# Performance work log

Measured on AMD Instinct MI355X. Metric: run time of the kernel, lower is better.

Reference implementation:

```python
import math
import jax
import jax.numpy as jnp
from jax import lax
import numpy as np


D_MODEL = 1024
BATCH = 8
SEQ = 4096
DEPTH = 2

GRID_W = 64
CTX_LEN = 256
EPS = 1e-6
ROPE_BASE = 10000.0

BR_WIDTH = D_MODEL // 2
A_DK = 128
A_DV = 128
A_HEADS = BR_WIDTH // A_DK
A_WIDTH = A_HEADS * A_DV
A_CONV = 5
A_CHUNK = 64
B_HD = 64
B_Q_HEADS = BR_WIDTH // B_HD
B_KV_HEADS = B_Q_HEADS // 4
B_WIDTH = B_Q_HEADS * B_HD
WINDOW = 128
B_BLOCK = 128
C_HD = 128
C_HEADS = BR_WIDTH // C_HD
C_WIDTH = C_HEADS * C_HD
C_CHUNK = 64
N_BRANCH = 3

SPLIT_SIZES = (3 * A_WIDTH, A_WIDTH, 2 * A_HEADS, 2 * A_HEADS,
               B_Q_HEADS * B_HD, 2 * B_KV_HEADS * B_HD, B_WIDTH,
               3 * C_WIDTH, C_WIDTH, N_BRANCH * D_MODEL)
SPLIT_POINTS = tuple(int(v) for v in np.cumsum(SPLIT_SIZES)[:-1])
IN_WIDTH = int(sum(SPLIT_SIZES))


def rms_norm(x, w):
    xf = x.astype(jnp.float32)
    y = xf * lax.rsqrt(jnp.mean(xf * xf, axis=-1, keepdims=True) + EPS)
    return (y * w.astype(jnp.float32)).astype(x.dtype)


def l2_normalize(x):
    xf = x.astype(jnp.float32)
    return xf * lax.rsqrt(jnp.sum(xf * xf, axis=-1, keepdims=True) + EPS)


def to_heads(x, h):
    b, t, _ = x.shape
    return x.reshape(b, t, h, -1).transpose(0, 2, 1, 3)


def from_heads(x):
    b, h, t, d = x.shape
    return x.transpose(0, 2, 1, 3).reshape(b, t, h * d)


def flip_t(a):
    return jnp.flip(a, axis=2)


def rope_angles(pos, n_freq):
    inv = ROPE_BASE ** (-jnp.arange(n_freq, dtype=jnp.float32) / n_freq)
    return pos[:, None] * inv[None, :]


def apply_rot(x, ang):
    x1, x2 = jnp.split(x, 2, axis=-1)
    cos = jnp.cos(ang).astype(x.dtype)
    sin = jnp.sin(ang).astype(x.dtype)
    return jnp.concatenate([x1 * cos - x2 * sin, x1 * sin + x2 * cos], axis=-1)


def apply_axial(x, ang_r, ang_c):
    half = x.shape[-1] // 2
    return jnp.concatenate([apply_rot(x[..., :half], ang_r), apply_rot(x[..., half:], ang_c)], axis=-1)


def short_conv(x, w):
    k = w.shape[0]
    p = k // 2
    return lax.conv_general_dilated(x, w[:, None, :].astype(x.dtype), window_strides=(1,),
                                    padding=[(p, p)], dimension_numbers=('NWC', 'WIO', 'NWC'),
                                    feature_group_count=x.shape[-1])


def gated_delta_chunk(q, k, v, g, beta, s0):
    b, h, t, dk = q.shape
    dv = v.shape[-1]
    c = A_CHUNK
    n = t // c
    q = q.reshape(b, h, n, c, dk)
    k = k.reshape(b, h, n, c, dk)
    v = v.reshape(b, h, n, c, dv)
    g = jnp.cumsum(g.reshape(b, h, n, c), axis=-1)
    beta = beta.reshape(b, h, n, c)
    incl = jnp.tril(jnp.ones((c, c), dtype=bool))
    strict = jnp.tril(jnp.ones((c, c), dtype=bool), -1)
    decay = jnp.exp(jnp.where(incl, g[..., :, None] - g[..., None, :], -jnp.inf))
    kb = k * beta[..., None]
    lmat = jnp.where(strict, jnp.einsum('bhnid,bhnjd->bhnij', kb, k) * decay, 0.0)
    eye = jnp.eye(c, dtype=jnp.float32)
    tinv = lax.linalg.triangular_solve(lmat + eye, jnp.broadcast_to(eye, lmat.shape),
                                       left_side=True, lower=True)
    u = jnp.einsum('bhnij,bhnjd->bhnid', tinv, v * beta[..., None])
    w = jnp.einsum('bhnij,bhnjd->bhnid', tinv, kb * jnp.exp(g)[..., None])
    qk = jnp.einsum('bhnid,bhnjd->bhnij', q, k) * decay
    q_dec = q * jnp.exp(g)[..., None]
    g_last = g[..., -1]
    k_tail = k * jnp.exp(g_last[..., None] - g)[..., None]

    def step(state, inp):
        u_n, w_n, qk_n, qd_n, kt_n, gl_n = inp
        v_new = u_n - jnp.einsum('bhcd,bhde->bhce', w_n, state)
        o_n = jnp.einsum('bhcd,bhde->bhce', qd_n, state) + jnp.einsum('bhij,bhje->bhie', qk_n, v_new)
        state = state * jnp.exp(gl_n)[..., None, None] + jnp.einsum('bhcd,bhce->bhde', kt_n, v_new)
        return state, o_n

    mv = lambda a: jnp.moveaxis(a, 2, 0)
    s_fin, o = lax.scan(step, s0, (mv(u), mv(w), mv(qk), mv(q_dec), mv(k_tail), mv(g_last)))
    return jnp.moveaxis(o, 0, 2).reshape(b, h, t, dv), s_fin


def delta_prep(qkv, b_raw, a_raw, conv_w, a_log, dt_bias):
    qkv = jax.nn.silu(short_conv(qkv, conv_w))
    q, k, v = jnp.split(qkv, 3, axis=-1)
    q = l2_normalize(to_heads(q, A_HEADS)) * (A_DK ** -0.5)
    k = l2_normalize(to_heads(k, A_HEADS))
    v = to_heads(v, A_HEADS).astype(jnp.float32)
    beta = jax.nn.sigmoid(b_raw.astype(jnp.float32)).transpose(0, 2, 1)
    g = -jnp.exp(a_log.astype(jnp.float32))[None, :, None] * jax.nn.softplus(
        (a_raw.astype(jnp.float32) + dt_bias.astype(jnp.float32)).transpose(0, 2, 1))
    return q, k, v, beta, g


def bidir_delta(q, k, v, beta, g, s0_f, s0_b):
    h = A_HEADS
    o_f, s_f = gated_delta_chunk(q, k, v, g[:, :h], beta[:, :h], s0_f)
    o_b, s_b = gated_delta_chunk(flip_t(q), flip_t(k), flip_t(v), flip_t(g[:, h:]), flip_t(beta[:, h:]), s0_b)
    return o_f + flip_t(o_b), s_f, s_b


def gated_head_rmsnorm(o, z, w):
    o = o * lax.rsqrt(jnp.mean(o * o, axis=-1, keepdims=True) + EPS) * w.astype(jnp.float32)
    return (from_heads(o) * jax.nn.silu(z.astype(jnp.float32))).astype(z.dtype)


def window_attention(q, k, v, k_ctx, v_ctx, sink):
    b, t, hq, dh = q.shape
    hkv = k.shape[2]
    grp = hq // hkv
    blk = B_BLOCK
    nb = t // blk
    l = k_ctx.shape[1]
    scale = dh ** -0.5
    qb = q.reshape(b, nb, blk, hkv, grp, dh)
    pad = ((0, 0), (blk, blk), (0, 0), (0, 0))
    kp = jnp.pad(k, pad).reshape(b, nb + 2, blk, hkv, dh)
    vp = jnp.pad(v, pad).reshape(b, nb + 2, blk, hkv, dh)
    kw = jnp.concatenate([kp[:, :-2], kp[:, 1:-1], kp[:, 2:]], axis=2)
    vw = jnp.concatenate([vp[:, :-2], vp[:, 1:-1], vp[:, 2:]], axis=2)
    s_win = jnp.einsum('bnqhgd,bnkhd->bnhgqk', qb, kw).astype(jnp.float32) * scale
    s_ctx = jnp.einsum('bnqhgd,blhd->bnhgql', qb, k_ctx).astype(jnp.float32) * scale
    rel = jnp.arange(3 * blk)[None, :] - blk - jnp.arange(blk)[:, None]
    kpos = jnp.arange(nb)[:, None] * blk - blk + jnp.arange(3 * blk)[None, :]
    valid = (jnp.abs(rel) <= WINDOW)[None] & ((kpos >= 0) & (kpos < t))[:, None, :]
    s_win = jnp.where(valid[None, :, None, None], s_win, -jnp.inf)
    sink_s = jnp.broadcast_to(sink.astype(jnp.float32).reshape(1, 1, hkv, grp, 1, 1), s_win.shape[:-1] + (1,))
    p = jax.nn.softmax(jnp.concatenate([sink_s, s_ctx, s_win], axis=-1), axis=-1)
    p_ctx = p[..., 1:1 + l].astype(v.dtype)
    p_win = p[..., 1 + l:].astype(v.dtype)
    o = (jnp.einsum('bnhgql,blhd->bnqhgd', p_ctx, v_ctx)
         + jnp.einsum('bnhgqk,bnkhd->bnqhgd', p_win, vw))
    return o.reshape(b, t, hq * dh)


def context_attention(q, k, v, sink):
    b, l, hq, dh = q.shape
    hkv = k.shape[2]
    grp = hq // hkv
    qg = q.reshape(b, l, hkv, grp, dh)
    s = jnp.einsum('bqhgd,bkhd->bhgqk', qg, k).astype(jnp.float32) * (dh ** -0.5)
    sink_s = jnp.broadcast_to(sink.astype(jnp.float32).reshape(1, hkv, grp, 1, 1), s.shape[:-1] + (1,))
    p = jax.nn.softmax(jnp.concatenate([sink_s, s], axis=-1), axis=-1)[..., 1:]
    o = jnp.einsum('bhgqk,bkhd->bqhgd', p.astype(v.dtype), v)
    return o.reshape(b, l, hq * dh)


def retention_chunk(q, k, v, log_gamma, s0):
    b, h, t, dk = q.shape
    dv = v.shape[-1]
    c = C_CHUNK
    n = t // c
    q = q.reshape(b, h, n, c, dk)
    k = k.reshape(b, h, n, c, dk)
    v = v.reshape(b, h, n, c, dv)
    idx = jnp.arange(c, dtype=jnp.float32)
    lg = log_gamma.astype(jnp.float32)[:, None]
    incl = jnp.tril(jnp.ones((c, c), dtype=bool))
    dmask = jnp.exp(jnp.where(incl, (idx[:, None] - idx[None, :]) * lg[:, :, None], -jnp.inf))
    o_inner = jnp.einsum('bhnij,bhnje->bhnie',
                         jnp.einsum('bhnid,bhnjd->bhnij', q, k) * dmask[None, :, None], v)
    q_dec = q * jnp.exp((idx + 1.0) * lg)[None, :, None, :, None]
    k_dec = k * jnp.exp((c - 1.0 - idx) * lg)[None, :, None, :, None]
    chunk_dec = jnp.exp(c * lg)[None, :, :, None]

    def step(state, inp):
        qd_n, kd_n, v_n = inp
        o_n = jnp.einsum('bhcd,bhde->bhce', qd_n, state)
        state = state * chunk_dec + jnp.einsum('bhcd,bhce->bhde', kd_n, v_n)
        return state, o_n

    mv = lambda a: jnp.moveaxis(a, 2, 0)
    s_fin, o_cross = lax.scan(step, s0, (mv(q_dec), mv(k_dec), mv(v)))
    o = o_inner + jnp.moveaxis(o_cross, 0, 2)
    return o.reshape(b, h, t, dv), s_fin


def retention_prep(qkv, ang):
    q, k, v = jnp.split(qkv, 3, axis=-1)
    q = to_heads(q, C_HEADS).astype(jnp.float32)
    k = to_heads(k, C_HEADS).astype(jnp.float32) * (C_HD ** -0.5)
    v = to_heads(v, C_HEADS).astype(jnp.float32)
    if ang is not None:
        q = apply_rot(q, ang)
        k = apply_rot(k, ang)
    return q, k, v


def bidir_retention(q, k, v, log_gamma, s0_f, s0_b):
    h = C_HEADS
    o_f, s_f = retention_chunk(q, k, v, log_gamma[:h], s0_f)
    o_b, s_b = retention_chunk(flip_t(q), flip_t(k), flip_t(v), log_gamma[h:], s0_b)
    return o_f + flip_t(o_b), s_f, s_b


def retention_out(o, z, w):
    mu = jnp.mean(o, axis=-1, keepdims=True)
    var = jnp.mean(jnp.square(o - mu), axis=-1, keepdims=True)
    o = from_heads((o - mu) * lax.rsqrt(var + EPS)) * w.astype(jnp.float32)
    return (o * jax.nn.silu(z.astype(jnp.float32))).astype(z.dtype)


def merge_branches(y_a, y_b, y_c, logits, w_br, w_o):
    g_a, g_b, g_c = jnp.split(jax.nn.sigmoid(logits), 3, axis=-1)
    merged = g_a * (y_a @ w_br[0]) + g_b * (y_b @ w_br[1]) + g_c * (y_c @ w_br[2])
    return merged @ w_o

# ... rest of the reference not shown
```

## Files before the change

kernel.hip:

```cpp
#ifndef CPU_EMU
#include <hip/hip_runtime.h>
#include <hip/hip_cooperative_groups.h>
#include <cstdio>
#include <cstdint>
namespace cg = cooperative_groups;
#define DEVI __device__ __forceinline__
#define HD __host__ __device__ __forceinline__
#define CFENCE() asm volatile("" ::: "memory")
#define LAUNDER(x) asm volatile("" : "+v"(x))
#define SCHEDB() __builtin_amdgcn_sched_barrier(0)
#else
#define CFENCE() do {} while (0)
#define LAUNDER(x) do {} while (0)
#define SCHEDB() do {} while (0)
#include <cstring>
#include <cmath>
#include <cstdio>
#include <cstdint>
#include <cstddef>
#define DEVI inline
#define HD inline
#endif

#ifndef CPU_EMU
// ... 620 lines not shown
    bf16x8 qf[2][2];
#pragma unroll
    for (int i = 0; i < 2; ++i)
#pragma unroll
        for (int s2 = 0; s2 < 2; ++s2) qf[i][s2] = ld8g(v.BQ + (mq0 + 16 * i + c) * 512 + hq * 64 + 32 * s2 + 8 * q);
    const int wlo = CTXQ ? 0 : (2 - blk > 0 ? 2 - blk : 0), whi = CTXQ ? 0 : (NCH_L + 2 - blk < 5 ? NCH_L + 2 - blk : 5);
    const int ntile = NCH_C + (whi - wlo);
    const int lrow = tid >> 3, lpc = tid & 7;
    auto tile_row0 = [&](int j, int& tstart) -> size_t { if (j < NCH_C) { tstart = -100000; return (size_t)ML + (size_t)b * CTXL + 64 * j; } tstart = 64 * (blk - 2 + wlo + (j - NCH_C)); return (size_t)b * SEQ + tstart; };
    U4 kr0, vr0, kr1, vr1;
    auto tload = [&](int j, U4& kr, U4& vr) { int ts; const size_t r0 = tile_row0(j, ts); const bf16_t* src = v.BKV + (r0 + lrow) * 256 + hkv * 64 + lpc * 8; kr = *(const U4*)src; vr = *(const U4*)(src + 128); };
    auto twrite = [&](int bufi, const U4& kr, const U4& vr) { LQ unsigned char* B = lds + bufi * AT_BUF; st16l(B + lrow * 144 + lpc * 16, kr); st16l(B + AT_V + lrow * 144 + lpc * 16, vr); };
    float mrun[2], lrun[2]; f32x4 ot[4][2];
    mrun[0] = mrun[1] = p.b_sink[layer * 8 + hq]; lrun[0] = lrun[1] = 1.0f;
#pragma unroll
    for (int dt = 0; dt < 4; ++dt) { ot[dt][0] = (f32x4){0.f, 0.f, 0.f, 0.f}; ot[dt][1] = (f32x4){0.f, 0.f, 0.f, 0.f}; }
    SYNC();
    tload(0, kr0, vr0); twrite(0, kr0, vr0); if (ntile > 1) tload(1, kr1, vr1);
    SYNC();
    auto tile_step = [&](int j, U4& kl, U4& vl, const U4& kw, const U4& vw) {
        LQ unsigned char* B = lds + (j & 1) * AT_BUF;
        if (j + 2 < ntile) tload(j + 2, kl, vl);
        int tstart; (void)tile_row0(j, tstart);
        f32x4 st[4][2];
#pragma unroll
        for (int kt = 0; kt < 4; ++kt) {
            const bf16x8 k0 = ld8l(B + (16 * kt + c) * 144 + (8 * q) * 2), k1 = ld8l(B + (16 * kt + c) * 144 + (32 + 8 * q) * 2);
#pragma unroll
            for (int i = 0; i < 2; ++i) { f32x4 acc = {0.f, 0.f, 0.f, 0.f}; acc = MFMA16(k0, qf[i][0], acc); acc = MFMA16(k1, qf[i][1], acc); st[kt][i] = acc * 0.125f; }
        }
        if (j >= NCH_C) {
#pragma unroll
            for (int i = 0; i < 2; ++i) { const int tq = 64 * blk + 32 * rh + 16 * i + c;
#pragma unroll
                for (int kt = 0; kt < 4; ++kt)
#pragma unroll
                    for (int r = 0; r < 4; ++r) { const int d = tstart + 16 * kt + 4 * q + r - tq; if (d > 128 || d < -128) st[kt][i][r] = -INFINITY; } }
        }
        bf16x8 pb[2][2];
#pragma unroll
        for (int i = 0; i < 2; ++i) {
            float mx = st[0][i][0];
#pragma unroll
            for (int kt = 0; kt < 4; ++kt)
#pragma unroll
                for (int r = 0; r < 4; ++r) mx = fmaxf(mx, st[kt][i][r]);
            mx = fmaxf(mx, shfl_f(mx, lane ^ 16)); mx = fmaxf(mx, shfl_f(mx, lane ^ 32));
            const float mnew = fmaxf(mrun[i], mx), alpha = FEXP(mrun[i] - mnew);
            float ls = 0.f;
#pragma unroll
            for (int kt = 0; kt < 4; ++kt)
#pragma unroll
                for (int r = 0; r < 4; ++r) { const float e = FEXP(st[kt][i][r] - mnew); st[kt][i][r] = e; ls += e; }
            ls += shfl_f(ls, lane ^ 16); ls += shfl_f(ls, lane ^ 32);
            lrun[i] = lrun[i] * alpha + ls; mrun[i] = mnew;
#pragma unroll
            for (int dt = 0; dt < 4; ++dt) ot[dt][i] = ot[dt][i] * alpha;
            pb[i][0] = packb(st[0][i], st[1][i]); pb[i][1] = packb(st[2][i], st[3][i]);
        }
#pragma unroll
        for (int dt = 0; dt < 4; ++dt)
#pragma unroll
            for (int ks = 0; ks < 2; ++ks) {
                const s16x4 lo = trread(B + AT_V + (32 * ks + 4 * q + (c >> 2)) * 144 + (16 * dt + 4 * (c & 3)) * 2);
                const s16x4 hi = trread(B + AT_V + (32 * ks + 16 + 4 * q + (c >> 2)) * 144 + (16 * dt + 4 * (c & 3)) * 2);
                bf16x8 vt; vt[0] = lo[0]; vt[1] = lo[1]; vt[2] = lo[2]; vt[3] = lo[3]; vt[4] = hi[0]; vt[5] = hi[1]; vt[6] = hi[2]; vt[7] = hi[3];
                ot[dt][0] = MFMA16(vt, pb[0][ks], ot[dt][0]); ot[dt][1] = MFMA16(vt, pb[1][ks], ot[dt][1]);
            }
        if (j + 1 < ntile) twrite((j + 1) & 1, kw, vw);
        SYNC();
    };
    for (int j = 0; j < ntile; j += 2) { tile_step(j, kr0, vr0, kr1, vr1); if (j + 1 < ntile) tile_step(j + 1, kr1, vr1, kr0, vr0); }
#pragma unroll
    for (int i = 0; i < 2; ++i) { const float il = 1.0f / lrun[i];
#pragma unroll
        for (int dt = 0; dt < 4; ++dt) { const f32x4 o4 = ot[dt][i] * il;
            unsigned long long w = (unsigned long long)pk2(o4[0], o4[1]) | ((unsigned long long)pk2(o4[2], o4[3]) << 32);
            *(unsigned long long*)((PRB ? v.PA : v.BQ) + (mq0 + 16 * i + c) * 512 + hq * 64 + 16 * dt + 4 * q) = w; } }
}
template <int PRB = 0> DEVI void phase_attn(const Ctx& cx, const Params& p, LQ unsigned char* lds, int layer) {
    const Views v = make_views(p.ws);
    const int nlat = NB * 2 * NCH_L, nctx = layer == 0 ? NB * 2 * NCH_C : 0;
    for (int item = cx.bid; item < nlat + nctx; item += cx.nblk) {
        if (item < nlat) attn_unit<false, PRB>(cx, p, v, lds, layer, item / (2 * NCH_L), (item / NCH_L) & 1, item % NCH_L);
        else { const int it = item - nlat; attn_unit<true, PRB>(cx, p, v, lds, layer, it / (2 * NCH_C), (it / NCH_C) & 1, it % NCH_C); }
    }
}

struct StG1 { bf16_t *AQKV, *BQ, *BKV, *CQKV, *HALO;
    DEVI void st8(int row, int col, const float* a) const {
        bf16_t* dst = col < 1536 ? AQKV + (size_t)row * 1536 + col : (col < 2048 ? BQ + (size_t)row * 512 + (col - 1536) : (col < 2304 ? BKV + (size_t)row * 256 + (col - 2048) : CQKV + (size_t)row * 1536 + (col - 2304)));
        const U4 w = pack8(a); *(U4*)dst = w;
        const int r64 = row & 63;
        if (col < 1536 && (r64 < 2 || r64 >= 62)) *(U4*)(HALO + ((size_t)(row >> 6) * 4 + (r64 < 2 ? r64 : r64 - 60)) * 1536 + col) = w; } };
struct StPlain { bf16_t* O; int ld;
    DEVI void st8(int row, int col, const float* a) const { *(U4*)(O + (size_t)row * ld + col) = pack8(a); } };
struct StMerge { const bf16_t* L; bf16_t* MRG; int br;
    DEVI void st8(int row, int col, const float* a) const {
        float lg[8], o[8]; unpack8(*(const U4*)(L + (size_t)row * NMG + br * 1024 + col), lg);
        if (br) unpack8(*(const U4*)(MRG + (size_t)row * DM + col), o); else { for (int e = 0; e < 8; ++e) o[e] = 0.f; }
        for (int e = 0; e < 8; ++e) o[e] += sigmoidf_(lg[e]) * a[e];
        *(U4*)(MRG + (size_t)row * DM + col) = pack8(o); }
    static constexpr bool HAS_LD = true;
    DEVI void ld8(int row, int col, U4& x0, U4& x1) const { x0 = *(const U4*)(L + (size_t)row * NMG + br * 1024 + col); if (br) x1 = *(const U4*)(MRG + (size_t)row * DM + col); else x1 = U4{0u, 0u, 0u, 0u}; }
    DEVI void fin8(int row, int col, const float* a, const U4& x0, const U4& x1) const {
        float lg[8], o[8]; unpack8(x0, lg); unpack8(x1, o);
        for (int e = 0; e < 8; ++e) o[e] += a[e] / (1.0f + FEXP(-lg[e]));
        *(U4*)(MRG + (size_t)row * DM + col) = pack8(o); } };
struct StMerge3 { const bf16_t* L; bf16_t* MRG;
    DEVI void st8(int row, int col, const float* a) const { const int br = col >> 10; StMerge{L, MRG, br}.st8(row - br * MT, col & 1023, a); }
    DEVI void ld8(int row, int col, U4& x0, U4& x1) const { const int br = col >> 10, r = row - br * MT, c = col & 1023; x0 = *(const U4*)(L + (size_t)r * NMG + br * 1024 + c); if (br) x1 = *(const U4*)(MRG + (size_t)r * DM + c); else x1 = U4{0u, 0u, 0u, 0u}; }
    DEVI void fin8(int row, int col, const float* a, const U4& x0, const U4& x1) const { const int br = col >> 10; StMerge{L, MRG, br}.fin8(row - br * MT, col & 1023, a, x0, x1); } };
struct StResid { const float *xlat, *xctx; float *olat, *octx; const float* mod;
    DEVI void st4(int row, int col, const float* a) const {
        const float* xi = row < ML ? xlat + (size_t)row * DM + col : xctx + (size_t)(row - ML) * DM + col;
        float* xo = row < ML ? olat + (size_t)row * DM + col : octx + (size_t)(row - ML) * DM + col;
        const int b = row < ML ? row / SEQ : NB; const float* g = mod + (size_t)b * 3072 + 2048 + col;
        for (int e = 0; e < 4; ++e) xo[e] = xi[e] + g[e] * a[e]; }
    DEVI f32x4 ldx(int row, int col) const { return ldg4(row < ML ? xlat + (size_t)row * DM + col : xctx + (size_t)(row - ML) * DM + col); }
    DEVI f32x4 ldgate(int row, int col) const { const int b = row < ML ? row / SEQ : NB; return ldg4(mod + (size_t)b * 3072 + 2048 + col); }
    DEVI void fin4(int row, int col, const f32x4& acc, const f32x4& x, const f32x4& g) const { stg4(row < ML ? olat + (size_t)row * DM + col : octx + (size_t)(row - ML) * DM + col, x + g * acc); } };

#ifndef CPU_EMU
namespace pg8 {
#define PG8_LAS __attribute__((address_space(3)))
typedef short bf16x8 __attribute__((ext_vector_type(8)));
typedef float f32x4 __attribute__((ext_vector_type(4)));
constexpr int BM = 256, BK = 64, HALF = 128, HTB = HALF * BK * 2, STAGE_BYTES = 8 * HTB, NXCD = 8, WGM = 8;
__host__ __device__ __forceinline__ int lds_byte(int r, int c) { const int st = (r >> 4) * 2 + (c >> 5), rr = r & 15, cc = c & 31, ob = rr * 64 + cc * 2; return st * 1024 + (ob ^ (((ob >> 9) & 1) << 5)); }
__host__ __device__ __forceinline__ void stage_rc(int b, int& R, int& C) { const int st = b / 1024, sb = b % 1024, swz = sb ^ (((sb >> 9) & 1) << 5); R = (st >> 1) * 16 + swz / 64; C = (st & 1) * 32 + (swz % 64) / 2; }
__host__ __device__ __forceinline__ int perm32(int rho) { const int n = rho >> 4, i = rho & 15; return 8 * (i >> 2) + 4 * n + (i & 3); }
struct Unit { int pm, pn; };
struct Gemm { const bf16_t* A; const bf16_t* Bt; int M, N, K; };
struct StaticOrder {
    int nM, nN, nwg, G, c;
    __host__ __device__ void init(int M, int N, int G_, int c_) { nM = M / BM; nN = N / BM; nwg = nM * nN; G = G_; c = c_; }
    __host__ __device__ bool next(int i, Unit& u) const {
        const long L = (long)i * G + c; if (L >= nwg) return false;
        int wgid = (int)L; { const int q = nwg / NXCD, r = nwg % NXCD, xcd = wgid % NXCD, off = wgid / NXCD; wgid = (xcd < r ? xcd * (q + 1) : r * (q + 1) + (xcd - r) * q) + off; }
        const int nig = WGM * nN, gid = wgid / nig, fm = gid * WGM, gsz = (nM - fm) < WGM ? (nM - fm) : WGM;
        u.pm = fm + ((wgid % nig) % gsz); u.pn = (wgid % nig) / gsz; return true;
    }
    __device__ __forceinline__ void a_ready(const Unit&) const {}
    __device__ __forceinline__ void done(const Unit&) const {}
};
struct BranchOrder {
    StaticOrder so;
    __host__ __device__ void init(int M, int G_, int c_) { so.init(M, 1024, G_, c_); }
    __host__ __device__ bool next(int i, Unit& u) const { Unit t; if (!so.next(i / 3, t)) return false; const int br = i % 3; u.pm = br * (MT / 256) + t.pm; u.pn = br * 4 + t.pn; return true; }
    __device__ __forceinline__ void a_ready(const Unit&) const {}
    __device__ __forceinline__ void done(const Unit&) const {}
};
template <class F> struct Epi8 {
    static constexpr bool PERM = true, AFTER_DRAIN = false; F f;
    __device__ __forceinline__ void operator()(const f32x4 (&acc)[2][2][4][2], const Unit& u, int wr, int wc, int fr, int fq) const {
        const int row0 = u.pm * BM + wr * 64 + fr, col0 = u.pn * BM + wc * 32 + 8 * fq;
#pragma unroll
        for (int ai = 0; ai < 2; ++ai)
#pragma unroll
            for (int m = 0; m < 4; ++m)
#pragma unroll
                for (int bj = 0; bj < 2; ++bj) { const f32x4 v0 = acc[ai][bj][m][0], v1 = acc[ai][bj][m][1];
                    const float a[8] = {v0[0], v0[1], v0[2], v0[3], v1[0], v1[1], v1[2], v1[3]};
                    f.st8(row0 + ai * HALF + m * 16, col0 + bj * HALF, a); }
    }
};
template <class F> struct Epi8L {
    static constexpr bool PERM = true, AFTER_DRAIN = false; F f;
    __device__ __forceinline__ void operator()(const f32x4 (&acc)[2][2][4][2], const Unit& u, int wr, int wc, int fr, int fq) const {
        const int row0 = u.pm * BM + wr * 64 + fr, col0 = u.pn * BM + wc * 32 + 8 * fq;
#pragma unroll
        for (int ai = 0; ai < 2; ++ai) {
            U4 x0[4][2], x1[4][2];
#pragma unroll
            for (int m = 0; m < 4; ++m)
#pragma unroll
                for (int bj = 0; bj < 2; ++bj) f.ld8(row0 + ai * HALF + m * 16, col0 + bj * HALF, x0[m][bj], x1[m][bj]);
#pragma unroll
            for (int m = 0; m < 4; ++m)
#pragma unroll
                for (int bj = 0; bj < 2; ++bj) { const f32x4 v0 = acc[ai][bj][m][0], v1 = acc[ai][bj][m][1];
                    const float a[8] = {v0[0], v0[1], v0[2], v0[3], v1[0], v1[1], v1[2], v1[3]};
                    f.fin8(row0 + ai * HALF + m * 16, col0 + bj * HALF, a, x0[m][bj], x1[m][bj]); }
        }
    }
};
struct SigTileStore { bf16_t* LT;
    __device__ __forceinline__ void st(const Unit& u, int slot, const float* a) const {
        float o[8];
#pragma unroll
        for (int e = 0; e < 8; ++e) o[e] = 1.0f / (1.0f + __expf(-a[e]));
        *(U4*)(LT + (((size_t)(u.pm * 12 + u.pn) * 8192 + slot) << 3)) = pack8(o); } };
template <class F> struct Epi8T {
    static constexpr bool PERM = true, AFTER_DRAIN = false; F f;
    __device__ __forceinline__ void operator()(const f32x4 (&acc)[2][2][4][2], const Unit& u, int wr, int wc, int fr, int fq) const {
        int wl = (wr * 4 + wc) * 64 + fq * 16 + fr; asm volatile("" : "+v"(wl));
#pragma unroll
        for (int ai = 0; ai < 2; ++ai)
#pragma unroll
            for (int m = 0; m < 4; ++m)
#pragma unroll
                for (int bj = 0; bj < 2; ++bj) { const f32x4 v0 = acc[ai][bj][m][0], v1 = acc[ai][bj][m][1];
                    const float a[8] = {v0[0], v0[1], v0[2], v0[3], v1[0], v1[1], v1[2], v1[3]};
                    f.st(u, ((ai * 4 + m) * 2 + bj) * 512 + wl, a); }
    }
};
struct MergeTile { const bf16_t* LT; bf16_t* SCR; bf16_t* MRG; };
struct Epi8M {
    static constexpr bool PERM = true, AFTER_DRAIN = false; MergeTile f;
    __device__ __forceinline__ void operator()(const f32x4 (&acc)[2][2][4][2], const Unit& u, int wr, int wc, int fr, int fq) const {
        const int br = u.pn >> 2, pm = u.pm - br * (MT / 256), pn = u.pn & 3;
        int wl = (wr * 4 + wc) * 64 + fq * 16 + fr; asm volatile("" : "+v"(wl));
        int row0 = pm * BM + wr * 64 + fr, col0 = pn * BM + wc * 32 + 8 * fq; asm volatile("" : "+v"(row0), "+v"(col0));
        const bf16_t* lt = f.LT + (((size_t)(pm * 12 + u.pn) * 8192) << 3);
#pragma unroll
        for (int ai = 0; ai < 2; ++ai) {
            U4 x0[4][2], x1[4][2];
#pragma unroll
            for (int m = 0; m < 4; ++m)
#pragma unroll
                for (int bj = 0; bj < 2; ++bj) { const int slot = ((ai * 4 + m) * 2 + bj) * 512 + wl;
                    x0[m][bj] = *(const U4*)(lt + ((size_t)slot << 3));
                    if (br) x1[m][bj] = *(const U4*)(f.SCR + ((size_t)slot << 3)); else x1[m][bj] = U4{0u, 0u, 0u, 0u}; }
#pragma unroll
            for (int m = 0; m < 4; ++m)
#pragma unroll
                for (int bj = 0; bj < 2; ++bj) { const f32x4 v0 = acc[ai][bj][m][0], v1 = acc[ai][bj][m][1];
                    const float a[8] = {v0[0], v0[1], v0[2], v0[3], v1[0], v1[1], v1[2], v1[3]};
                    float g[8], o[8]; unpack8(x0[m][bj], g); unpack8(x1[m][bj], o);
#pragma unroll
                    for (int e = 0; e < 8; ++e) o[e] += g[e] * a[e];
                    const int slot = ((ai * 4 + m) * 2 + bj) * 512 + wl;
                    if (br < 2) *(U4*)(f.SCR + ((size_t)slot << 3)) = pack8(o);
                    else *(U4*)(f.MRG + (size_t)(row0 + ai * HALF + m * 16) * DM + col0 + bj * HALF) = pack8(o); }
        }
    }
};
template <class F> struct Epi4L {
    static constexpr bool PERM = false, AFTER_DRAIN = false; F f;
    __device__ __forceinline__ void operator()(const f32x4 (&acc)[2][2][4][2], const Unit& u, int wr, int wc, int fr, int fq) const {
        const int row0 = u.pm * BM + wr * 64 + fr, col0 = u.pn * BM + wc * 32 + 4 * fq;
        f32x4 g[2][2];
#pragma unroll
        for (int bj = 0; bj < 2; ++bj)
#pragma unroll
            for (int n = 0; n < 2; ++n) g[bj][n] = f.ldgate(u.pm * BM, col0 + bj * HALF + n * 16);
#pragma unroll
        for (int ai = 0; ai < 2; ++ai) {
            f32x4 xr[4][2][2];
#pragma unroll
            for (int m = 0; m < 4; ++m)
#pragma unroll
                for (int bj = 0; bj < 2; ++bj)
#pragma unroll
                    for (int n = 0; n < 2; ++n) xr[m][bj][n] = f.ldx(row0 + ai * HALF + m * 16, col0 + bj * HALF + n * 16);
#pragma unroll
            for (int m = 0; m < 4; ++m)
#pragma unroll
                for (int bj = 0; bj < 2; ++bj)
#pragma unroll
                    for (int n = 0; n < 2; ++n) f.fin4(row0 + ai * HALF + m * 16, col0 + bj * HALF + n * 16, acc[ai][bj][m][n], xr[m][bj][n], g[bj][n]);
        }
    }
};
template <class F> struct Epi4 {
    static constexpr bool PERM = false, AFTER_DRAIN = false; F f;
    __device__ __forceinline__ void operator()(const f32x4 (&acc)[2][2][4][2], const Unit& u, int wr, int wc, int fr, int fq) const {
        const int row0 = u.pm * BM + wr * 64 + fr, col0 = u.pn * BM + wc * 32 + 4 * fq;
#pragma unroll
        for (int ai = 0; ai < 2; ++ai)
#pragma unroll
            for (int m = 0; m < 4; ++m)
#pragma unroll
                for (int bj = 0; bj < 2; ++bj)
#pragma unroll
                    for (int n = 0; n < 2; ++n) { const f32x4 v0 = acc[ai][bj][m][n]; const float a[4] = {v0[0], v0[1], v0[2], v0[3]};
                        f.st4(row0 + ai * HALF + m * 16, col0 + bj * HALF + n * 16, a); }
    }
};

template <class Epi, class Sched, bool ALIGN_EPI = false, bool SP2 = false>
__device__ __forceinline__ void gemm_phase(PG8_LAS unsigned char* lds, const int tid, const Gemm g, const Sched& S, const Epi& E) {
    const int wid = __builtin_amdgcn_readfirstlane(tid >> 6), lane = tid & 63, wr = wid >> 2, wc = wid & 3, fr = lane & 15, fq = lane >> 4;
    const int K = g.K, nt = K / BK;
    unsigned voffA[2], voffB[2];
#pragma unroll
    for (int i = 0; i < 2; ++i) { int R, C; stage_rc(tid * 16 + i * 8192, R, C); const int Rb = Epi::PERM ? ((R & ~31) + perm32(R & 31)) : R;
        voffA[i] = (unsigned)(R * K + C) * 2u; voffB[i] = (unsigned)(Rb * K + C) * 2u; }
    const size_t kstep = (size_t)(BK * 2);
    const size_t hstep = (size_t)HALF * K * 2;
    const size_t tstep = 2 * hstep;
    const unsigned ldsw = (unsigned)wid * 1024u;
    const int aoff = lds_byte(wr * 64 + fr, fq * 8), boff = lds_byte(wc * 32 + fr, fq * 8);
#define PG8_SA(b, h) (((b) * 2 + (h)) * HTB)
#define PG8_SB(b, h) ((4 + (b) * 2 + (h)) * HTB)
#define PG8_STAGE(bufoff, gbase, voff) do { _Pragma("unroll") for (int _i = 0; _i < 2; ++_i) \
        __builtin_amdgcn_global_load_lds((const unsigned*)((const char*)(gbase) + (voff)[_i]), (PG8_LAS unsigned*)(lds + (bufoff) + ldsw + _i * 8192), 16, 0, 0); } while (0)
#define PG8_LDA(dst, b, h) do { _Pragma("unroll") for (int m = 0; m < 4; ++m) _Pragma("unroll") for (int k = 0; k < 2; ++k) dst[m][k] = *(const PG8_LAS bf16x8*)(lds + PG8_SA(b, h) + aoff + m * 2048 + k * 1024); } while (0)
#define PG8_LDB(dst, b, h) do { _Pragma("unroll") for (int n = 0; n < 2; ++n) _Pragma("unroll") for (int k = 0; k < 2; ++k) dst[n][k] = *(const PG8_LAS bf16x8*)(lds + PG8_SB(b, h) + boff + n * 2048 + k * 1024); } while (0)
#define PG8_MMA(ai, bj, At, Bt) do { __builtin_amdgcn_s_setprio(1); _Pragma("unroll") for (int m = 0; m < 4; ++m) _Pragma("unroll") for (int n = 0; n < 2; ++n) _Pragma("unroll") for (int k = 0; k < 2; ++k) \
        acc[ai][bj][m][n] = __builtin_amdgcn_mfma_f32_16x16x32_bf16(Bt[n][k], At[m][k], acc[ai][bj][m][n], 0, 0, 0); __builtin_amdgcn_s_setprio(0); } while (0)
#define PG8_WAIT_V(n) asm volatile("s_waitcnt vmcnt(" #n ")" ::: "memory")
#define PG8_WAIT_L(n) asm volatile("s_waitcnt lgkmcnt(" #n ")" ::: "memory")
#define PG8_BAR __builtin_amdgcn_s_barrier()
#define PG8_SCHED __builtin_amdgcn_sched_barrier(0)
    Unit cur, nxt; int ui = 0;
    if (!S.next(0, cur)) return;
    f32x4 acc[2][2][4][2];
#pragma unroll
    for (int a = 0; a < 2; ++a)
#pragma unroll
        for (int b = 0; b < 2; ++b)
#pragma unroll
            for (int m = 0; m < 4; ++m)
#pragma unroll
                for (int n = 0; n < 2; ++n) acc[a][b][m][n] = (f32x4){0.f, 0.f, 0.f, 0.f};
    bf16x8 At[4][2], B0[2][2], B1[2][2];
    const char* cA = (const char*)g.A + (size_t)cur.pm * tstep; const char* cB = (const char*)g.Bt + (size_t)cur.pn * tstep;
    S.a_ready(cur);
    if constexpr (SP2) {
        PG8_STAGE(PG8_SB(0, 0), cB, voffB); PG8_STAGE(PG8_SB(0, 1), cB + hstep, voffB); PG8_STAGE(PG8_SA(0, 0), cA, voffA); PG8_STAGE(PG8_SA(0, 1), cA + hstep, voffA);
        if (wr == 1) PG8_BAR;
        PG8_WAIT_V(2); PG8_BAR;
        PG8_STAGE(PG8_SB(1, 0), cB + kstep, voffB); PG8_STAGE(PG8_SA(1, 0), cA + kstep, voffA); PG8_STAGE(PG8_SB(1, 1), cB + hstep + kstep, voffB);
        PG8_WAIT_V(6); PG8_BAR;
    } else {
        PG8_STAGE(PG8_SB(0, 0), cB, voffB); PG8_STAGE(PG8_SA(0, 0), cA, voffA); PG8_STAGE(PG8_SB(0, 1), cB + hstep, voffB); PG8_STAGE(PG8_SA(0, 1), cA + hstep, voffA);
        if (wr == 1) PG8_BAR;
        PG8_WAIT_V(4); PG8_BAR;
        PG8_STAGE(PG8_SB(1, 0), cB + kstep, voffB); PG8_STAGE(PG8_SA(1, 0), cA + kstep, voffA); PG8_STAGE(PG8_SB(1, 1), cB + hstep + kstep, voffB);
        PG8_WAIT_V(6); PG8_BAR;
    }
    for (;;) {
        const bool has_next = S.next(ui + 1, nxt);
        const char* nA = has_next ? (const char*)g.A + (size_t)nxt.pm * tstep : cA; const char* nB = has_next ? (const char*)g.Bt + (size_t)nxt.pn * tstep : cB;
        for (int t = 0; t < nt; t += 2) {
            const bool last = (t == nt - 2);
            const char* a1 = cA + (size_t)(t + 1) * kstep;
            const char* a2 = last ? nA : cA + (size_t)(t + 2) * kstep; const char* b2 = last ? nB : cB + (size_t)(t + 2) * kstep;
            const char* a3 = a2 + kstep; const char* b3 = b2 + kstep;
            if (last && has_next) S.a_ready(nxt);
            if constexpr (SP2) {
            PG8_LDB(B0, 0, 0); PG8_LDB(B1, 0, 1); PG8_SCHED; PG8_LDA(At, 0, 0); PG8_STAGE(PG8_SA(1, 1), a1 + hstep, voffA);
            PG8_WAIT_V(8); PG8_WAIT_L(0); PG8_BAR; PG8_MMA(0, 0, At, B0); PG8_MMA(0, 1, At, B1); PG8_BAR; PG8_SCHED;
            PG8_LDA(At, 0, 1); PG8_STAGE(PG8_SB(0, 0), b2, voffB); PG8_STAGE(PG8_SB(0, 1), b2 + hstep, voffB); PG8_STAGE(PG8_SA(0, 0), a2, voffA);
            PG8_WAIT_V(8); PG8_WAIT_L(0); PG8_BAR; PG8_MMA(1, 0, At, B0); PG8_MMA(1, 1, At, B1); PG8_BAR; PG8_SCHED;
            PG8_LDB(B0, 1, 0); PG8_LDB(B1, 1, 1); PG8_SCHED; PG8_LDA(At, 1, 0); PG8_STAGE(PG8_SA(0, 1), a2 + hstep, voffA);
            PG8_WAIT_V(8); PG8_WAIT_L(0); PG8_BAR; PG8_MMA(0, 0, At, B0); PG8_MMA(0, 1, At, B1); PG8_BAR; PG8_SCHED;
            PG8_LDA(At, 1, 1); PG8_STAGE(PG8_SB(1, 0), b3, voffB); PG8_STAGE(PG8_SB(1, 1), b3 + hstep, voffB); PG8_STAGE(PG8_SA(1, 0), a3, voffA);
            PG8_WAIT_V(8); PG8_WAIT_L(0); PG8_BAR; PG8_MMA(1, 0, At, B0); PG8_MMA(1, 1, At, B1); PG8_BAR; PG8_SCHED;
            } else {
            PG8_LDB(B0, 0, 0); PG8_SCHED; PG8_LDA(At, 0, 0); PG8_STAGE(PG8_SA(1, 1), a1 + hstep, voffA);
            PG8_WAIT_L(8); PG8_BAR; PG8_WAIT_L(0); PG8_MMA(0, 0, At, B0); PG8_BAR; PG8_SCHED;
            PG8_LDB(B1, 0, 1); PG8_STAGE(PG8_SB(0, 0), b2, voffB);
            PG8_BAR; PG8_WAIT_L(0); PG8_MMA(0, 1, At, B1); PG8_BAR;
            PG8_LDA(At, 0, 1); PG8_STAGE(PG8_SA(0, 0), a2, voffA);
            PG8_BAR; PG8_WAIT_L(0); PG8_MMA(1, 0, At, B0); PG8_BAR; PG8_SCHED;
            PG8_STAGE(PG8_SB(0, 1), b2 + hstep, voffB);
            PG8_WAIT_V(6); PG8_BAR; PG8_MMA(1, 1, At, B1); PG8_BAR;
            PG8_LDB(B0, 1, 0); PG8_SCHED; PG8_LDA(At, 1, 0); PG8_STAGE(PG8_SA(0, 1), a2 + hstep, voffA);
            PG8_WAIT_L(8); PG8_BAR; PG8_WAIT_L(0); PG8_MMA(0, 0, At, B0); PG8_BAR; PG8_SCHED;
            PG8_LDB(B1, 1, 1); PG8_STAGE(PG8_SB(1, 0), b3, voffB);
            PG8_BAR; PG8_WAIT_L(0); PG8_MMA(0, 1, At, B1); PG8_BAR;
            PG8_LDA(At, 1, 1); PG8_STAGE(PG8_SA(1, 0), a3, voffA);
            PG8_BAR; PG8_WAIT_L(0); PG8_MMA(1, 0, At, B0); PG8_BAR; PG8_SCHED;
            PG8_STAGE(PG8_SB(1, 1), b3 + hstep, voffB);
            PG8_WAIT_V(6); PG8_BAR; PG8_MMA(1, 1, At, B1); PG8_BAR;
            }
        }
        if constexpr (ALIGN_EPI) { if (wr == 0) PG8_BAR; }
        if constexpr (!Epi::AFTER_DRAIN) { E(acc, cur, wr, wc, fr, fq); S.done(cur); }
        if (!has_next) break;
#pragma unroll
        for (int a = 0; a < 2; ++a)
#pragma unroll
            for (int b = 0; b < 2; ++b)
#pragma unroll
                for (int m = 0; m < 4; ++m)
#pragma unroll
                    for (int n = 0; n < 2; ++n) acc[a][b][m][n] = (f32x4){0.f, 0.f, 0.f, 0.f};
        cur = nxt; cA = nA; cB = nB; ++ui;
        if constexpr (ALIGN_EPI) { if (wr == 1) PG8_BAR; }
    }
    PG8_WAIT_V(0);
    if constexpr (!ALIGN_EPI) { if (wr == 0) PG8_BAR; }
    PG8_BAR;
#undef PG8_SA
#undef PG8_SB
#undef PG8_STAGE
#undef PG8_LDA
#undef PG8_LDB
#undef PG8_MMA
#undef PG8_WAIT_V
#undef PG8_WAIT_L
#undef PG8_BAR
#undef PG8_SCHED
}
}

template <class F> __device__ __forceinline__ void run_gemm8(PG8_LAS unsigned char* lds, const Ctx& cx, const bf16_t* A, const bf16_t* Bt, int M, int N, int K, const F& f) {
    pg8::Gemm g{A, Bt, M, N, K}; pg8::StaticOrder S; S.init(M, N, cx.nblk, cx.bid);
    pg8::Epi8<F> E{f};
    pg8::gemm_phase<pg8::Epi8<F>, pg8::StaticOrder, true, true>(lds, cx.tid, g, S, E);
}
template <class F> __device__ __forceinline__ void run_gemm4(PG8_LAS unsigned char* lds, const Ctx& cx, const bf16_t* A, const bf16_t* Bt, int M, int N, int K, const F& f) {
    pg8::Gemm g{A, Bt, M, N, K}; pg8::StaticOrder S; S.init(M, N, cx.nblk, cx.bid);
    pg8::Epi4L<F> E{f};
    pg8::gemm_phase<pg8::Epi4L<F>, pg8::StaticOrder, true, true>(lds, cx.tid, g, S, E);
}
__device__ __forceinline__ void run_gemm_branches(PG8_LAS unsigned char* lds, const Ctx& cx, const bf16_t* Y, const bf16_t* WBl, int mrows, const StMerge3& f, bf16_t* scratch) {
    pg8::Gemm g{Y, WBl, 3 * MT, 3 * 1024, 512}; pg8::BranchOrder S; S.init(mrows, cx.nblk, cx.bid);
    pg8::Epi8M E{pg8::MergeTile{f.L, scratch + (size_t)cx.bid * 65536, f.MRG}};
    pg8::gemm_phase<pg8::Epi8M, pg8::BranchOrder, true, true>(lds, cx.tid, g, S, E);
}
__device__ __forceinline__ void run_gemm_logits(PG8_LAS unsigned char* lds, const Ctx& cx, const bf16_t* A, const bf16_t* Bt, int M, bf16_t* LT) {
    pg8::Gemm g{A, Bt, M, NMG, DM}; pg8::StaticOrder S; S.init(M, NMG, cx.nblk, cx.bid);
    pg8::Epi8T<pg8::SigTileStore> E{pg8::SigTileStore{LT}};
    pg8::gemm_phase<pg8::Epi8T<pg8::SigTileStore>, pg8::StaticOrder, true, true>(lds, cx.tid, g, S, E);
}
template <class F> __device__ __forceinline__ void run_gemm8L(PG8_LAS unsigned char* lds, const Ctx& cx, const bf16_t* A, const bf16_t* Bt, int M, int N, int K, const F& f) {
    pg8::Gemm g{A, Bt, M, N, K}; pg8::StaticOrder S; S.init(M, N, cx.nblk, cx.bid);
    pg8::Epi8L<F> E{f};
    pg8::gemm_phase<pg8::Epi8L<F>, pg8::StaticOrder, true, true>(lds, cx.tid, g, S, E);
}
#else
template <class F> void run_gemm8(unsigned char*, const Ctx&, const bf16_t* A, const bf16_t* Bt, int M, int N, int K, const F& f) {
#pragma omp parallel for schedule(dynamic, 8)
    for (int r = 0; r < M; ++r) for (int c0 = 0; c0 < N; c0 += 8) { float a[8];
        for (int e = 0; e < 8; ++e) { float s = 0.f; const bf16_t* ar = A + (size_t)r * K; const bf16_t* br = Bt + (size_t)(c0 + e) * K; for (int k = 0; k < K; ++k) s += bf2f(ar[k]) * bf2f(br[k]); a[e] = s; }
        f.st8(r, c0, a); }
}
inline void run_gemm_logits(unsigned char* l, const Ctx& c, const bf16_t* A, const bf16_t* Bt, int M, bf16_t* L) { run_gemm8(l, c, A, Bt, M, NMG, DM, StPlain{L, NMG}); }
inline void run_gemm_branches(unsigned char* l, const Ctx& c, const bf16_t* Y, const bf16_t* WBl, int mrows, const StMerge3& f, bf16_t*) {
    for (int br = 0; br < 3; ++br) run_gemm8(l, c, Y + (size_t)br * MT * 512, WBl + (size_t)br * DM * 512, mrows, DM, 512, StMerge{f.L, f.MRG, br}); }
template <class F> void run_gemm8L(unsigned char* l, const Ctx& c, const bf16_t* A, const bf16_t* Bt, int M, int N, int K, const F& f) { run_gemm8(l, c, A, Bt, M, N, K, f); }
template <class F> void run_gemm4(unsigned char*, const Ctx&, const bf16_t* A, const bf16_t* Bt, int M, int N, int K, const F& f) {
#pragma omp parallel for schedule(dynamic, 8)
    for (int r = 0; r < M; ++r) for (int c0 = 0; c0 < N; c0 += 4) { float a[4];
        for (int e = 0; e < 4; ++e) { float s = 0.f; const bf16_t* ar = A + (size_t)r * K; const bf16_t* br = Bt + (size_t)(c0 + e) * K; for (int k = 0; k < K; ++k) s += bf2f(ar[k]) * bf2f(br[k]); a[e] = s; }
        f.st4(r, c0, a); }
}
#endif

#ifndef PROBE_S
#define PROBE_S -1
#endif
constexpr int PPL = 11;
constexpr int NPHASE = 2 + PPL * NLAYER;
template <int PH> DEVI void run_phase_t(LQ unsigned char* lds, const Ctx& cx, const Params& p) {
    const Views v = make_views(p.ws, p.out);
    if constexpr (PH >= 100) { constexpr int layer = (PH - 100) / 10, kind = (PH - 100) % 10;
        if constexpr (kind == 0) phase_conv<0>(cx, p, layer); else if constexpr (kind == 1) phase_prep2(cx, p, layer); else phase_tmat(cx, p, lds, layer); }
    else if constexpr (PH == 0) { phase_prep(cx, p, lds); }
    else if constexpr (PH == NPHASE - 1) { phase_final(cx, p); }
    else {
        constexpr int layer = (PH - 1) / PPL, s = (PH - 1) % PPL;
        constexpr int mrows = layer == NLAYER - 1 ? ML : MT;
        if constexpr (s == 0) { phase_norm(cx, p, layer); if constexpr (layer > 0) { SYNC(); phase_prep_w(cx, p, lds, layer); } }
        else if constexpr (s == 1) run_gemm8(lds, cx, v.XN, v.W1, MT, N1, DM, StG1{v.AQKV, v.BQ, v.BKV, v.CQKV, v.HALO});
        else if constexpr (s == 2) phase_conv<0>(cx, p, layer);
        else if constexpr (s == 3) phase_prep2(cx, p, layer);
        else if constexpr (s == 4) { phase_tmat(cx, p, lds, layer); phase_attn<0>(cx, p, lds, layer); }
        else if constexpr (s == 5) phase_scan<0>(cx, p, lds, layer);
        else if constexpr (s == 6) run_gemm8(lds, cx, v.XN, v.WZ, mrows, NZ, DM, StPlain{v.Z, NZ});
        else if constexpr (s == 7) phase_y(cx, p, layer);
        else if constexpr (s == 8) run_gemm_logits(lds, cx, v.XN, v.WM, mrows, v.L);
        else if constexpr (s == 9) run_gemm_branches(lds, cx, v.Y, v.WB, mrows, StMerge3{v.L, v.MRG}, v.T);
        else run_gemm4(lds, cx, v.MRG, v.WO, mrows, DM, DM,
                       StResid{layer == 0 ? p.x : p.out, layer == 0 ? p.ctx : v.CTX1, p.out, v.CTX1, v.MOD + (size_t)layer * (NB + 1) * 3072});
    }
}
HD bool phase_is_gemm(int ph) { if (ph == 0 || ph == NPHASE - 1) return false; const int s = (ph - 1) % PPL; return s == 1 || s == 6 || s >= 8; }
#define MK_PHASE_LIST(X) X(0) X(1) X(2) X(3) X(4) X(5) X(6) X(7) X(8) X(9) X(10) X(11) X(12) X(13) X(14) X(15) X(16) X(17) X(18) X(19) X(20) X(21) X(22) X(23)
static_assert(NPHASE == 24, "phase list");
#ifdef CPU_EMU
inline void run_phase(unsigned char* lds, const Ctx& cx, const Params& p, int ph) {
    switch (ph) {
#define X(k) case k: run_phase_t<k>(lds, cx, p); break;
        MK_PHASE_LIST(X)
#undef X
    }
}
#endif

#ifndef CPU_EMU
constexpr int LDS_BYTES = 147456;
constexpr int LDS_BARST = 147392;
#define XB_TMO      128
#define XB_XCNT(j)  (256  + 64 * (j))
#define XB_XSUB(j)  (1280 + 64 * (j))
#define XB_XGEN(j)  (2304 + 64 * (j))
#define XB_TOP      3328
#define XB_TOPGEN   3392
#define XCD_BAR_WORDS 3456
#define XB_SPIN_CAP (1u << 22)
__device__ __forceinline__ unsigned xb_ld(unsigned* p)              { return __hip_atomic_load(p, __ATOMIC_RELAXED, __HIP_MEMORY_SCOPE_AGENT); }
__device__ __forceinline__ unsigned xb_add(unsigned* p, unsigned v) { return __hip_atomic_fetch_add(p, v, __ATOMIC_RELAXED, __HIP_MEMORY_SCOPE_AGENT); }
__device__ __forceinline__ unsigned xb_xcc_id() { return (unsigned)__builtin_amdgcn_s_getreg((3 << 11) | 20) & 0xFu; }
#define XB_SPIN(cond, bar) do { unsigned _sp = 0; while (cond) { __builtin_amdgcn_s_sleep(1); \
    if ((++_sp & 255u) == 0u) { if (xb_ld(&(bar)[XB_TMO])) break; if (_sp > XB_SPIN_CAP) { atomicAdd(&(bar)[XB_TMO], 1u); break; } } } } while (0)
struct XcdBarrier { unsigned* bar; unsigned x; volatile PG8_LAS unsigned* st; };
__device__ __forceinline__ void xcd_barrier_complete(unsigned* bar, unsigned x, unsigned G, unsigned& nloc, unsigned& nx) {
    unsigned sum, cnt, mine, sp = 0u;
    for (;;) {
        sum = 0u; cnt = 0u; mine = 0u;
#pragma unroll
        for (unsigned j = 0; j < 16; ++j) { const unsigned c = xb_ld(&bar[XB_XCNT(j)]); sum += c; cnt += (c > 0u) ? 1u : 0u; mine = (j == x) ? c : mine; }
        if (sum == G) break;
        __builtin_amdgcn_s_sleep(1);
        if ((++sp & 255u) == 0u) { if (xb_ld(&bar[XB_TMO])) break; if (sp > XB_SPIN_CAP) { atomicAdd(&bar[XB_TMO], 1u); break; } }
    }
    nloc = mine > 0u ? mine : 1u; nx = cnt > 0u ? cnt : 1u;
}
__device__ __forceinline__ void xcd_barrier(const XcdBarrier& b, int tid, unsigned G) {
    asm volatile("s_waitcnt vmcnt(0)" ::: "memory");
    __syncthreads();
    if (tid == 0) {
        unsigned* bar = b.bar;
        __builtin_amdgcn_s_waitcnt(0);
        unsigned nloc = b.st[0], nx = b.st[1];
        if (nloc == 0u) { xcd_barrier_complete(bar, b.x, G, nloc, nx); b.st[0] = nloc; b.st[1] = nx; }
        const unsigned old = xb_add(&bar[XB_XSUB(b.x)], 1u);
        const unsigned gen = old / nloc;
        if (old + 1u == (gen + 1u) * nloc) {
            __builtin_amdgcn_fence(__ATOMIC_RELEASE, "agent");
            asm volatile("s_waitcnt vmcnt(0)" ::: "memory");
            const unsigned og = xb_add(&bar[XB_TOP], 1u);
            const unsigned tg = og / nx;
            if (og + 1u == (tg + 1u) * nx) xb_add(&bar[XB_TOPGEN], 1u);
            else XB_SPIN(xb_ld(&bar[XB_TOPGEN]) == tg, bar);
            __builtin_amdgcn_fence(__ATOMIC_ACQUIRE, "agent");
            xb_add(&bar[XB_XGEN(b.x)], 1u);
            asm volatile("s_waitcnt vmcnt(0)" ::: "memory");
        } else {
            XB_SPIN(xb_ld(&bar[XB_XGEN(b.x)]) == gen, bar);
            __builtin_amdgcn_fence(__ATOMIC_ACQUIRE, "agent");
            asm volatile("s_waitcnt vmcnt(0)" ::: "memory");
        }
    }
    __syncthreads();
}

__device__ __forceinline__ void load_args(Params& pl, const Params& p) {
#if defined(__HIP_DEVICE_COMPILE__)
    const __attribute__((address_space(4))) unsigned long long* q4 = (const __attribute__((address_space(4))) unsigned long long*)__builtin_amdgcn_kernarg_segment_ptr();
    asm volatile("" : "+s"(q4) :: "memory");
    unsigned long long w[sizeof(Params) / 8];
#pragma unroll
    for (int i = 0; i < (int)(sizeof(Params) / 8); ++i) w[i] = q4[i];
    __builtin_memcpy(&pl, w, sizeof(Params));
#else
    pl = p;
#endif
}
__global__ void __launch_bounds__(512, 2) mk_fwd(Params p) {
    extern __shared__ __attribute__((aligned(16))) unsigned char lds_raw[];
    PG8_LAS unsigned char* lds = (PG8_LAS unsigned char*)lds_raw;
    cg::grid_group grid = cg::this_grid();
    const int ph_lo = p.ph_lo, ph_hi = p.ph_hi;
    const int wave_s = __builtin_amdgcn_readfirstlane((int)threadIdx.x >> 6);
    volatile PG8_LAS unsigned* bst = (volatile PG8_LAS unsigned*)(lds + LDS_BARST);
    if (threadIdx.x < 2) bst[threadIdx.x] = 0u;
    __syncthreads();
    XcdBarrier bar; bar.bar = (unsigned*)p.ws; bar.x = xb_xcc_id(); bar.st = bst;
    if (threadIdx.x == 0) (void)xb_add(&bar.bar[XB_XCNT(bar.x)], 1u);
#define X(k) if (k >= 100 || (ph_lo <= k && k < ph_hi)) { \
// ... 42 lines not shown
```

Baseline: 3.370 ms.

## Carry branch-merge accumulators in registers instead of bf16 scratch round-trips

The three-branch merge GEMM now keeps the fp32 accumulator across consecutive branch tiles of the same output. Between branches it rescales the accumulator by the current gate and by the reciprocal of the next branch's gate, so the following GEMM accumulates on top of it. This removes the per-block bf16 scratch writes and reads and the intermediate rounding. The cost is a division by sigmoid gates, which can lose precision when a gate value is tiny; it is clamped at 1e-12. It also depends on BranchOrder placing a tile's branches back-to-back on the same block.

```diff
diff --git a/kernel.hip b/kernel.hip
--- a/kernel.hip
+++ b/kernel.hip
@@ -796,7 +796,7 @@
     __device__ __forceinline__ void done(const Unit&) const {}
 };
 template <class F> struct Epi8 {
-    static constexpr bool PERM = true, AFTER_DRAIN = false; F f;
+    static constexpr bool PERM = true, AFTER_DRAIN = false, CARRY = false; F f;
     __device__ __forceinline__ void operator()(const f32x4 (&acc)[2][2][4][2], const Unit& u, int wr, int wc, int fr, int fq) const {
         const int row0 = u.pm * BM + wr * 64 + fr, col0 = u.pn * BM + wc * 32 + 8 * fq;
 #pragma unroll
@@ -810,7 +810,7 @@
     }
 };
 template <class F> struct Epi8L {
-    static constexpr bool PERM = true, AFTER_DRAIN = false; F f;
+    static constexpr bool PERM = true, AFTER_DRAIN = false, CARRY = false; F f;
     __device__ __forceinline__ void operator()(const f32x4 (&acc)[2][2][4][2], const Unit& u, int wr, int wc, int fr, int fq) const {
         const int row0 = u.pm * BM + wr * 64 + fr, col0 = u.pn * BM + wc * 32 + 8 * fq;
 #pragma unroll
@@ -836,7 +836,7 @@
         for (int e = 0; e < 8; ++e) o[e] = 1.0f / (1.0f + __expf(-a[e]));
         *(U4*)(LT + (((size_t)(u.pm * 12 + u.pn) * 8192 + slot) << 3)) = pack8(o); } };
 template <class F> struct Epi8T {
-    static constexpr bool PERM = true, AFTER_DRAIN = false; F f;
+    static constexpr bool PERM = true, AFTER_DRAIN = false, CARRY = false; F f;
     __device__ __forceinline__ void operator()(const f32x4 (&acc)[2][2][4][2], const Unit& u, int wr, int wc, int fr, int fq) const {
         int wl = (wr * 4 + wc) * 64 + fq * 16 + fr; asm volatile("" : "+v"(wl));
 #pragma unroll
@@ -851,7 +851,7 @@
 };
 struct MergeTile { const bf16_t* LT; bf16_t* SCR; bf16_t* MRG; };
 struct Epi8M {
-    static constexpr bool PERM = true, AFTER_DRAIN = false; MergeTile f;
+    static constexpr bool PERM = true, AFTER_DRAIN = false, CARRY = false; MergeTile f;
     __device__ __forceinline__ void operator()(const f32x4 (&acc)[2][2][4][2], const Unit& u, int wr, int wc, int fr, int fq) const {
         const int br = u.pn >> 2, pm = u.pm - br * (MT / 256), pn = u.pn & 3;
         int wl = (wr * 4 + wc) * 64 + fq * 16 + fr; asm volatile("" : "+v"(wl));
@@ -880,8 +880,51 @@
         }
     }
 };
+__device__ __forceinline__ void gate_scale(f32x4 (&acc)[2][2][4][2], const bf16_t* lt, int wl, bool recip) {
+#pragma unroll
+    for (int ai = 0; ai < 2; ++ai) {
+        U4 g[4][2];
+#pragma unroll
+        for (int m = 0; m < 4; ++m)
+#pragma unroll
+            for (int bj = 0; bj < 2; ++bj) g[m][bj] = *(const U4*)(lt + ((size_t)(((ai * 4 + m) * 2 + bj) * 512 + wl) << 3));
+#pragma unroll
+        for (int m = 0; m < 4; ++m)
+#pragma unroll
+            for (int bj = 0; bj < 2; ++bj) { float f[8]; unpack8(g[m][bj], f);
+                if (recip) {
+#pragma unroll
+                    for (int e = 0; e < 8; ++e) f[e] = __builtin_amdgcn_rcpf(fmaxf(f[e], 1e-12f)); }
+                acc[ai][bj][m][0] = acc[ai][bj][m][0] * (f32x4){f[0], f[1], f[2], f[3]}; acc[ai][bj][m][1] = acc[ai][bj][m][1] * (f32x4){f[4], f[5], f[6], f[7]}; }
+    }
+}
+struct EpiMergeCarry {
+    static constexpr bool PERM = true, AFTER_DRAIN = false, CARRY = true; const bf16_t* LT; bf16_t* MRG;
+    __device__ __forceinline__ bool carry(const Unit& u) const { return (u.pn >> 2) < 2; }
+    __device__ __forceinline__ void operator()(f32x4 (&acc)[2][2][4][2], const Unit& u, int wr, int wc, int fr, int fq) const {
+        const int br = u.pn >> 2, pm = u.pm - br * (MT / 256), pn = u.pn & 3;
+        int wl = (wr * 4 + wc) * 64 + fq * 16 + fr; asm volatile("" : "+v"(wl));
+        const bf16_t* lt = LT + (((size_t)(pm * 12 + u.pn) * 8192) << 3);
+        if (br < 2) { gate_scale(acc, lt, wl, false); gate_scale(acc, lt + ((size_t)4 * 8192 << 3), wl, true); return; }
+        int row0 = pm * BM + wr * 64 + fr, col0 = pn * BM + wc * 32 + 8 * fq; asm volatile("" : "+v"(row0), "+v"(col0));
+#pragma unroll
+        for (int ai = 0; ai < 2; ++ai) {
+            U4 g[4][2];
+#pragma unroll
+            for (int m = 0; m < 4; ++m)
+#pragma unroll
+                for (int bj = 0; bj < 2; ++bj) g[m][bj] = *(const U4*)(lt + ((size_t)(((ai * 4 + m) * 2 + bj) * 512 + wl) << 3));
+#pragma unroll
+            for (int m = 0; m < 4; ++m)
+#pragma unroll
+                for (int bj = 0; bj < 2; ++bj) { float f[8], o[8]; unpack8(g[m][bj], f); const f32x4 v0 = acc[ai][bj][m][0], v1 = acc[ai][bj][m][1];
+                    o[0] = v0[0] * f[0]; o[1] = v0[1] * f[1]; o[2] = v0[2] * f[2]; o[3] = v0[3] * f[3]; o[4] = v1[0] * f[4]; o[5] = v1[1] * f[5]; o[6] = v1[2] * f[6]; o[7] = v1[3] * f[7];
+                    *(U4*)(MRG + (size_t)(row0 + ai * HALF + m * 16) * DM + col0 + bj * HALF) = pack8(o); }
+        }
+    }
+};
 template <class F> struct Epi4L {
-    static constexpr bool PERM = false, AFTER_DRAIN = false; F f;
+    static constexpr bool PERM = false, AFTER_DRAIN = false, CARRY = false; F f;
     __device__ __forceinline__ void operator()(const f32x4 (&acc)[2][2][4][2], const Unit& u, int wr, int wc, int fr, int fq) const {
         const int row0 = u.pm * BM + wr * 64 + fr, col0 = u.pn * BM + wc * 32 + 4 * fq;
         f32x4 g[2][2];
@@ -908,7 +951,7 @@
     }
 };
 template <class F> struct Epi4 {
-    static constexpr bool PERM = false, AFTER_DRAIN = false; F f;
+    static constexpr bool PERM = false, AFTER_DRAIN = false, CARRY = false; F f;
     __device__ __forceinline__ void operator()(const f32x4 (&acc)[2][2][4][2], const Unit& u, int wr, int wc, int fr, int fq) const {
         const int row0 = u.pm * BM + wr * 64 + fr, col0 = u.pn * BM + wc * 32 + 4 * fq;
 #pragma unroll
@@ -1015,6 +1058,8 @@
         if constexpr (ALIGN_EPI) { if (wr == 0) PG8_BAR; }
         if constexpr (!Epi::AFTER_DRAIN) { E(acc, cur, wr, wc, fr, fq); S.done(cur); }
         if (!has_next) break;
+        bool keep = false; if constexpr (Epi::CARRY) keep = E.carry(cur);
+        if (!keep) {
 #pragma unroll
         for (int a = 0; a < 2; ++a)
 #pragma unroll
@@ -1023,6 +1068,7 @@
                 for (int m = 0; m < 4; ++m)
 #pragma unroll
                     for (int n = 0; n < 2; ++n) acc[a][b][m][n] = (f32x4){0.f, 0.f, 0.f, 0.f};
+        }
         cur = nxt; cA = nA; cB = nB; ++ui;
         if constexpr (ALIGN_EPI) { if (wr == 1) PG8_BAR; }
     }
@@ -1052,10 +1098,10 @@
     pg8::Epi4L<F> E{f};
     pg8::gemm_phase<pg8::Epi4L<F>, pg8::StaticOrder, true, true>(lds, cx.tid, g, S, E);
 }
-__device__ __forceinline__ void run_gemm_branches(PG8_LAS unsigned char* lds, const Ctx& cx, const bf16_t* Y, const bf16_t* WBl, int mrows, const StMerge3& f, bf16_t* scratch) {
+__device__ __forceinline__ void run_gemm_branches(PG8_LAS unsigned char* lds, const Ctx& cx, const bf16_t* Y, const bf16_t* WBl, int mrows, const StMerge3& f, bf16_t*) {
     pg8::Gemm g{Y, WBl, 3 * MT, 3 * 1024, 512}; pg8::BranchOrder S; S.init(mrows, cx.nblk, cx.bid);
-    pg8::Epi8M E{pg8::MergeTile{f.L, scratch + (size_t)cx.bid * 65536, f.MRG}};
-    pg8::gemm_phase<pg8::Epi8M, pg8::BranchOrder, true, true>(lds, cx.tid, g, S, E);
+    pg8::EpiMergeCarry E{f.L, f.MRG};
+    pg8::gemm_phase<pg8::EpiMergeCarry, pg8::BranchOrder, true, true>(lds, cx.tid, g, S, E);
 }
 __device__ __forceinline__ void run_gemm_logits(PG8_LAS unsigned char* lds, const Ctx& cx, const bf16_t* A, const bf16_t* Bt, int M, bf16_t* LT) {
     pg8::Gemm g{A, Bt, M, NMG, DM}; pg8::StaticOrder S; S.init(M, NMG, cx.nblk, cx.bid);
```

After: 3.312 ms. No clear change (-1.7%).
